# Kernel optimization log

Hardware: AMD Instinct MI355X
Metric: run time of the kernel (lower is better)

## Reference

```python
"""Hybrid autoregressive decoder trunk with interleaved + parallel token mixers.

Even layers: stick-breaking attention heads (A) and forgetting-attention heads (B) run as parallel
head groups. They share one combined input projection, whose columns are partitioned into
A:{q,k,v}, B:{q,k,v} and B's per-head forget-gate logits. Head outputs are concatenated and passed
through one output projection.
Odd layers: differential attention (C). Its two softmax maps per head both carry a T5 relative
position bias from one table shared by all layers.
Every layer: x += mixer(RMSNorm(x)); x += SwiGLU(RMSNorm(x)).
QK-norm (per-head RMSNorm of q and k) is applied in the softmax mixers B and C.
All mixers are causal; attention is swept in 128-query blocks over the causal key prefix.

Inputs: x (BATCH, SEQ, D_MODEL) float32 plus parameters from setup_inputs().
Output: (BATCH, SEQ, D_MODEL).
"""
import math
import jax, jax.numpy as jnp
from jax import lax

D_MODEL = 1024
BATCH = 16
SEQ = 2048
DEPTH = 4

HEAD_DIM = 64
N_HEADS_SB = D_MODEL // (2 * HEAD_DIM)
N_HEADS_FOX = D_MODEL // (2 * HEAD_DIM)
N_HEADS_DIFF = D_MODEL // (2 * HEAD_DIM)
DIFF_V_DIM = 2 * HEAD_DIM
D_FF = ((8 * D_MODEL + 3 * 256 - 1) // (3 * 256)) * 256
N_BUCKETS = 32
MAX_DISTANCE = 128
Q_BLOCK = 128
RMS_EPS = 1e-6

SB_WIDTH = N_HEADS_SB * HEAD_DIM
FOX_WIDTH = N_HEADS_FOX * HEAD_DIM
EVEN_IN = 3 * SB_WIDTH + 3 * FOX_WIDTH + N_HEADS_FOX
EVEN_MIX = SB_WIDTH + FOX_WIDTH
DIFF_QK = N_HEADS_DIFF * 2 * HEAD_DIM
DIFF_V = N_HEADS_DIFF * DIFF_V_DIM
DIFF_IN = 2 * DIFF_QK + DIFF_V
N_EVEN = (DEPTH + 1) // 2
N_ODD = DEPTH // 2


def rms_norm(x, g):
    xf = x.astype(jnp.float32)
    y = xf * lax.rsqrt(jnp.mean(xf * xf, axis=-1, keepdims=True) + RMS_EPS)
    return y * g.astype(jnp.float32)


def split_heads(t, n_heads, dim):
    b, s, _ = t.shape
    return t.reshape(b, s, n_heads, dim).transpose(0, 2, 1, 3)


def merge_heads(t):
    b, h, s, d = t.shape
    return t.transpose(0, 2, 1, 3).reshape(b, s, h * d)


def sweep_query_blocks(block_fn, seq_len):
    return jnp.concatenate(
        [block_fn(i * Q_BLOCK, (i + 1) * Q_BLOCK) for i in range(seq_len // Q_BLOCK)], axis=2)


def stick_breaking_attention(q, k, v):
    scale = HEAD_DIM ** -0.5

    def block(start, end):
        z = jnp.einsum('bhqd,bhkd->bhqk', q[:, :, start:end], k[:, :, :end]) * scale
        t_pos = jnp.arange(start, end)[:, None]
        s_pos = jnp.arange(end)[None, :]
        strict = s_pos < t_pos
        log_1m_beta = jnp.where(strict, jax.nn.log_sigmoid(-z), 0.0)
        between = lax.cumsum(log_1m_beta, axis=3, reverse=True) - log_1m_beta
        w = jnp.where(strict, jnp.exp(jax.nn.log_sigmoid(z) + between), 0.0)
        return jnp.einsum('bhqk,bhkd->bhqd', w, v[:, :, :end])

    return sweep_query_blocks(block, q.shape[2])


def forgetting_attention(q, k, v, log_f):
    scale = HEAD_DIM ** -0.5
    c = jnp.cumsum(log_f, axis=-1)

    def block(start, end):
        z = jnp.einsum('bhqd,bhkd->bhqk', q[:, :, start:end], k[:, :, :end]) * scale
        z = z + c[:, :, start:end, None] - c[:, :, None, :end]
        causal = jnp.arange(end)[None, :] <= jnp.arange(start, end)[:, None]
        p = jax.nn.softmax(jnp.where(causal, z, -jnp.inf), axis=-1)
        return jnp.einsum('bhqk,bhkd->bhqd', p, v[:, :, :end])

    return sweep_query_blocks(block, q.shape[2])


def t5_bucket(dist):
    max_exact = N_BUCKETS // 2
    nf = jnp.maximum(dist, 1).astype(jnp.float32)
    large = max_exact + (jnp.log(nf / max_exact) / math.log(MAX_DISTANCE / max_exact)
                         * (N_BUCKETS - max_exact)).astype(jnp.int32)
    large = jnp.minimum(large, N_BUCKETS - 1)
    return jnp.where(dist < max_exact, dist, large)


def differential_attention(q1, q2, k1, k2, v, lam, rel_bias):
    scale = HEAD_DIM ** -0.5
    table = rel_bias.astype(jnp.float32)

    def block(start, end):
        t_pos = jnp.arange(start, end)[:, None]
        s_pos = jnp.arange(end)[None, :]
        causal = s_pos <= t_pos
        bias = table[t5_bucket(jnp.maximum(t_pos - s_pos, 0))].transpose(2, 0, 1)[None]
        s1 = jnp.einsum('bhqd,bhkd->bhqk', q1[:, :, start:end], k1[:, :, :end]) * scale + bias
        s2 = jnp.einsum('bhqd,bhkd->bhqk', q2[:, :, start:end], k2[:, :, :end]) * scale + bias
        p1 = jax.nn.softmax(jnp.where(causal, s1, -jnp.inf), axis=-1)
        p2 = jax.nn.softmax(jnp.where(causal, s2, -jnp.inf), axis=-1)
        return jnp.einsum('bhqk,bhkd->bhqd', p1 - lam * p2, v[:, :, :end])

    return sweep_query_blocks(block, q1.shape[2])


def even_mixer(h, w_in, forget_b, gq, gk, w_out):
    proj = jnp.einsum('bsd,de->bse', h, w_in)
    cuts = [SB_WIDTH, 2 * SB_WIDTH, 3 * SB_WIDTH, 3 * SB_WIDTH + FOX_WIDTH,
            3 * SB_WIDTH + 2 * FOX_WIDTH, 3 * SB_WIDTH + 3 * FOX_WIDTH]
    qa, ka, va, qb, kb, vb, fg = jnp.split(proj, cuts, axis=-1)
    f32 = jnp.float32
    o_a = stick_breaking_attention(split_heads(qa, N_HEADS_SB, HEAD_DIM).astype(f32),
                                   split_heads(ka, N_HEADS_SB, HEAD_DIM).astype(f32),
                                   split_heads(va, N_HEADS_SB, HEAD_DIM).astype(f32))
    qb = rms_norm(split_heads(qb, N_HEADS_FOX, HEAD_DIM), gq)
    kb = rms_norm(split_heads(kb, N_HEADS_FOX, HEAD_DIM), gk)
    log_f = jax.nn.log_sigmoid(fg.astype(f32) + forget_b.astype(f32)).transpose(0, 2, 1)
    o_b = forgetting_attention(qb, kb, split_heads(vb, N_HEADS_FOX, HEAD_DIM).astype(f32), log_f)
    o = jnp.concatenate([merge_heads(o_a), merge_heads(o_b)], axis=-1).astype(h.dtype)
    return jnp.einsum('bse,ed->bsd', o, w_out)


def diff_mixer(h, w_in, gq, gk, lq1, lk1, lq2, lk2, subln_g, w_out, rel_bias, layer_idx):
    b, s, _ = h.shape
    proj = jnp.einsum('bsd,de->bse', h, w_in)
    q, k, v = jnp.split(proj, [DIFF_QK, 2 * DIFF_QK], axis=-1)
    q = rms_norm(q.reshape(b, s, N_HEADS_DIFF, 2, HEAD_DIM), gq)
    k = rms_norm(k.reshape(b, s, N_HEADS_DIFF, 2, HEAD_DIM), gk)
    q1, q2 = q[..., 0, :].transpose(0, 2, 1, 3), q[..., 1, :].transpose(0, 2, 1, 3)
    k1, k2 = k[..., 0, :].transpose(0, 2, 1, 3), k[..., 1, :].transpose(0, 2, 1, 3)
    v = split_heads(v, N_HEADS_DIFF, DIFF_V_DIM).astype(jnp.float32)
    lam_init = 0.8 - 0.6 * math.exp(-0.3 * layer_idx)
    f32 = jnp.float32
    lam = (jnp.exp(jnp.sum(lq1.astype(f32) * lk1.astype(f32)))
           - jnp.exp(jnp.sum(lq2.astype(f32) * lk2.astype(f32))) + lam_init)
    o = differential_attention(q1, q2, k1, k2, v, lam, rel_bias)
    o = rms_norm(o, subln_g) * (1.0 - lam_init)
    return jnp.einsum('bse,ed->bsd', merge_heads(o).astype(h.dtype), w_out)


def swiglu(h, w_gate, w_up, w_down):
    a = jnp.einsum('bsd,df->bsf', h, w_gate)
    u = jnp.einsum('bsd,df->bsf', h, w_up)
    return jnp.einsum('bsf,fd->bsd', jax.nn.silu(a) * u, w_down)


def setup_inputs(seed: int = 0) -> dict:
    key = jax.random.key(seed)
    ks = jax.random.split(key, 24)
    f32 = jnp.float32

    def dense(k, shape, fan_in):
        return jax.random.normal(k, shape, f32) * fan_in ** -0.5

    def gain(k, shape):
        return 1.0 + 0.02 * jax.random.normal(k, shape, f32)

    return {
        "x": jax.random.normal(ks[0], (BATCH, SEQ, D_MODEL), f32),
        "attn_norm_g": gain(ks[1], (DEPTH, D_MODEL)),
        "ffn_norm_g": gain(ks[2], (DEPTH, D_MODEL)),
        "even_w_in": dense(ks[3], (N_EVEN, D_MODEL, EVEN_IN), D_MODEL),
        "fox_forget_b": 3.0 + 0.5 * jax.random.normal(ks[4], (N_EVEN, N_HEADS_FOX), f32),
        "fox_q_norm_g": gain(ks[5], (N_EVEN, HEAD_DIM)),
        "fox_k_norm_g": gain(ks[6], (N_EVEN, HEAD_DIM)),
        "even_w_out": dense(ks[7], (N_EVEN, EVEN_MIX, D_MODEL), EVEN_MIX),
        "diff_w_in": dense(ks[8], (N_ODD, D_MODEL, DIFF_IN), D_MODEL),
        "diff_q_norm_g": gain(ks[9], (N_ODD, HEAD_DIM)),
        "diff_k_norm_g": gain(ks[10], (N_ODD, HEAD_DIM)),
        "diff_lambda_q1": 0.1 * jax.random.normal(ks[11], (N_ODD, HEAD_DIM), f32),
        "diff_lambda_k1": 0.1 * jax.random.normal(ks[12], (N_ODD, HEAD_DIM), f32),
        "diff_lambda_q2": 0.1 * jax.random.normal(ks[13], (N_ODD, HEAD_DIM), f32),
        "diff_lambda_k2": 0.1 * jax.random.normal(ks[14], (N_ODD, HEAD_DIM), f32),
        "diff_subln_g": gain(ks[15], (N_ODD, DIFF_V_DIM)),
        "diff_w_out": dense(ks[16], (N_ODD, DIFF_V, D_MODEL), DIFF_V),
        "rel_bias": 0.5 * jax.random.normal(ks[17], (N_BUCKETS, N_HEADS_DIFF), f32),
        "ffn_w_gate": dense(ks[18], (DEPTH, D_MODEL, D_FF), D_MODEL),
        "ffn_w_up": dense(ks[19], (DEPTH, D_MODEL, D_FF), D_MODEL),
        "ffn_w_down": dense(ks[20], (DEPTH, D_FF, D_MODEL), D_FF),
    }


def reference(x, attn_norm_g, ffn_norm_g, even_w_in, fox_forget_b, fox_q_norm_g, fox_k_norm_g,
              even_w_out, diff_w_in, diff_q_norm_g, diff_k_norm_g, diff_lambda_q1, diff_lambda_k1,
              diff_lambda_q2, diff_lambda_k2, diff_subln_g, diff_w_out, rel_bias,
              ffn_w_gate, ffn_w_up, ffn_w_down):
    for layer in range(DEPTH):
        h = rms_norm(x, attn_norm_g[layer]).astype(x.dtype)
        if layer % 2 == 0:
            e = layer // 2
            mix = even_mixer(h, even_w_in[e], fox_forget_b[e], fox_q_norm_g[e], fox_k_norm_g[e],
                             even_w_out[e])
        else:
            o = layer // 2
            mix = diff_mixer(h, diff_w_in[o], diff_q_norm_g[o], diff_k_norm_g[o],
                             diff_lambda_q1[o], diff_lambda_k1[o], diff_lambda_q2[o],
                             diff_lambda_k2[o], diff_subln_g[o], diff_w_out[o], rel_bias, layer)
        x = x + mix.astype(x.dtype)
        h = rms_norm(x, ffn_norm_g[layer]).astype(x.dtype)
        x = x + swiglu(h, ffn_w_gate[layer], ffn_w_up[layer], ffn_w_down[layer]).astype(x.dtype)
    return x
```

## Files before the change

kernel.hip:

```cpp
#include <hip/hip_runtime.h>
#include <hip/hip_cooperative_groups.h>
#include <cstdio>
#include <cstdint>
namespace cg = cooperative_groups;
__device__ __forceinline__ float xor32f(float v) { const unsigned u = __builtin_bit_cast(unsigned, v); auto rr = __builtin_amdgcn_permlane32_swap(u, u, false, false); return __builtin_bit_cast(float, rr[0] ^ rr[1] ^ u); }
template <int MASK> __device__ __forceinline__ float shx(float v) {
    if (MASK == 32) return xor32f(v);
    return __builtin_bit_cast(float, __builtin_amdgcn_ds_swizzle(__builtin_bit_cast(int, v), (MASK << 10) | 0x1f));
}
__device__ __forceinline__ float shup(float v, int lane, int o) { return __builtin_bit_cast(float, __builtin_amdgcn_ds_bpermute(((lane - o) & 63) << 2, __builtin_bit_cast(int, v))); }
__device__ __forceinline__ int opaque_tid() { int t = (int)threadIdx.x; asm volatile("" : "+v"(t)); return t; }

namespace pg8 {
#define PG8_LAS __attribute__((address_space(3)))
typedef unsigned short bf16_t;
typedef short bf16x8 __attribute__((ext_vector_type(8)));
typedef float f32x4 __attribute__((ext_vector_type(4)));
typedef unsigned u32x4 __attribute__((ext_vector_type(4)));
constexpr int BM = 256, BK = 64, HALF = 128, HTB = HALF * BK * 2  , STAGE_BYTES = 8 * HTB, NXCD = 8, WGM = 8;

__host__ __device__ __forceinline__ int lds_byte(int r, int c) { const int st = (r >> 4) * 2 + (c >> 5), rr = r & 15, cc = c & 31, ob = rr * 64 + cc * 2; return st * 1024 + (ob ^ (((ob >> 9) & 1) << 5)); }
__host__ __device__ __forceinline__ void stage_rc(int b, int& R, int& C) { const int st = b / 1024, sb = b % 1024, swz = sb ^ (((sb >> 9) & 1) << 5); R = (st >> 1) * 16 + swz / 64; C = (st & 1) * 32 + (swz % 64) / 2; }
__host__ __device__ __forceinline__ int perm32(int rho) { const int n = rho >> 4, i = rho & 15; return 8 * (i >> 2) + 4 * n + (i & 3); }

// ... 2 lines not shown

struct StaticOrder {
    int nM, nN, nwg, G, c;
    __host__ __device__ void init(int M, int N, int G_, int c_) { nM = M / BM; nN = N / BM; nwg = nM * nN; G = G_; c = c_; }
    __host__ __device__ bool next(int i, Unit& u) const {
        const long L = (long)i * G + c; if (L >= nwg) return false;
        int wgid = (int)L; { const int q = nwg / NXCD, r = nwg % NXCD, xcd = wgid % NXCD, off = wgid / NXCD; wgid = (xcd < r ? xcd * (q + 1) : r * (q + 1) + (xcd - r) * q) + off; }
        const int nig = WGM * nN, gid = wgid / nig, fm = gid * WGM, gsz = (nM - fm) < WGM ? (nM - fm) : WGM;
        u.pm = fm + ((wgid % nig) % gsz); u.pn = (wgid % nig) / gsz; return true;
    }
    __device__ __forceinline__ void a_ready(const Unit&) const {}
    __device__ __forceinline__ void done(const Unit&) const {}
};

typedef float f32x2 __attribute__((ext_vector_type(2)));
typedef __bf16 bf16x2_t __attribute__((ext_vector_type(2)));
typedef unsigned u32x2 __attribute__((ext_vector_type(2)));
__device__ __forceinline__ unsigned cvtpk(float lo, float hi) { f32x2 v = {lo, hi}; bf16x2_t b = __builtin_convertvector(v, bf16x2_t); return __builtin_bit_cast(unsigned, b); }
constexpr float RMS_EPS_F = 1e-6f;
constexpr float LOG2E_F = 1.4426950408889634f;
constexpr float C2_F = 0.125f * LOG2E_F;
__device__ __forceinline__ void load_rstd(const float* ssq, int row0, int fq, float (&rs)[2][4]) {
#pragma unroll
    for (int ai = 0; ai < 2; ++ai)
#pragma unroll
        for (int m = 0; m < 4; ++m) {
            const f32x4 v = *(const f32x4*)(ssq + (size_t)(row0 + ai * HALF + m * 16) * 16 + 4 * fq);
            float s = (v[0] + v[1]) + (v[2] + v[3]);
            s += shx<16>(s); s += shx<32>(s);
            rs[ai][m] = rsqrtf(s * (1.0f / 1024.0f) + RMS_EPS_F);
        }
}
struct EpiQKV {
    static constexpr bool PERM = true, AFTER_DRAIN = false;
    bf16_t* Q; const float* ssq; const float* gq; const float* gk; int odd;
    __device__ __forceinline__ void operator()(const f32x4 (&acc)[2][2][4][2], const Unit& u, int wr, int wc, int fr, int fq) const {
        const int buf = u.pn >> 2, pl = u.pn & 3;
        const int row0 = u.pm * BM + wr * 64 + fr;
        const int colbase = 256 * pl + 64 * wc + 8 * fq;
        bf16_t* base = Q + (size_t)buf * (size_t)(32u << 20);
        const bool norm = (buf < 2) && (odd || pl >= 2);
        const float sc = (buf == 0) ? C2_F : 1.0f;
        const float* g = gq + ((buf == 0) ? 0 : (gk - gq));
        const f32x4 one4 = (f32x4){1.f, 1.f, 1.f, 1.f};
        const float* gp = g + 8 * fq;
        const f32x4 g00 = (norm ? *(const f32x4*)(gp) : one4) * sc, g01 = (norm ? *(const f32x4*)(gp + 4) : one4) * sc;
        const f32x4 g10 = (norm ? *(const f32x4*)(gp + 32) : one4) * sc, g11 = (norm ? *(const f32x4*)(gp + 36) : one4) * sc;
        float rs[2][4]; load_rstd(ssq, row0, fq, rs);
#pragma unroll
        for (int ai = 0; ai < 2; ++ai)
#pragma unroll
            for (int m = 0; m < 4; ++m) {
                float mul = rs[ai][m];
                if (norm) {
                    float ss = 0.f;
#pragma unroll
                    for (int bj = 0; bj < 2; ++bj)
#pragma unroll
                        for (int n = 0; n < 2; ++n) { const f32x4 x = acc[ai][bj][m][n]; ss += (x[0] * x[0] + x[1] * x[1]) + (x[2] * x[2] + x[3] * x[3]); }
                    ss += shx<16>(ss); ss += shx<32>(ss);
                    mul *= rsqrtf(ss * mul * mul * (1.0f / 64.0f) + RMS_EPS_F);
                }
                bf16_t* rowp = base + (size_t)(row0 + ai * HALF + m * 16) * 1024 + colbase;
                {   const f32x4 v0 = acc[ai][0][m][0] * mul * g00, v1 = acc[ai][0][m][1] * mul * g01;
                    u32x4 w; w.x = cvtpk(v0[0], v0[1]); w.y = cvtpk(v0[2], v0[3]); w.z = cvtpk(v1[0], v1[1]); w.w = cvtpk(v1[2], v1[3]);
                    *(u32x4*)(rowp) = w; }
                {   const f32x4 v0 = acc[ai][1][m][0] * mul * g10, v1 = acc[ai][1][m][1] * mul * g11;
                    u32x4 w; w.x = cvtpk(v0[0], v0[1]); w.y = cvtpk(v0[2], v0[3]); w.z = cvtpk(v1[0], v1[1]); w.w = cvtpk(v1[2], v1[3]);
                    *(u32x4*)(rowp + 32) = w; }
            }
    }
};
struct EpiSwiGLU {
    static constexpr bool PERM = true, AFTER_DRAIN = false;
    bf16_t* H; const float* ssq;
    __device__ __forceinline__ void operator()(const f32x4 (&acc)[2][2][4][2], const Unit& u, int wr, int wc, int fr, int fq) const {
        const int row0 = u.pm * BM + wr * 64 + fr;
        const int col0 = 128 * u.pn + 32 * wc + 8 * fq;
        float rs[2][4]; load_rstd(ssq, row0, fq, rs);
#pragma unroll
        for (int ai = 0; ai < 2; ++ai)
#pragma unroll
            for (int m = 0; m < 4; ++m) {
                const float mul = rs[ai][m], nml = -mul * LOG2E_F, mul2 = mul * mul;
                float hv[8];
#pragma unroll
                for (int n = 0; n < 2; ++n)
#pragma unroll
                    for (int i = 0; i < 4; ++i) {
                        const float ag = acc[ai][0][m][n][i];
                        const float e = __builtin_amdgcn_exp2f(ag * nml);
                        hv[4 * n + i] = (ag * acc[ai][1][m][n][i]) * (mul2 * __builtin_amdgcn_rcpf(1.0f + e));
                    }
                u32x4 w; w.x = cvtpk(hv[0], hv[1]); w.y = cvtpk(hv[2], hv[3]); w.z = cvtpk(hv[4], hv[5]); w.w = cvtpk(hv[6], hv[7]);
                *(u32x4*)(H + (size_t)(row0 + ai * HALF + m * 16) * 2816 + col0) = w;
            }
    }
};
struct EpiResid {
    static constexpr bool PERM = true, AFTER_DRAIN = false;
    bf16_t* xb; float* out; float* ssq_out; int last;
    __device__ __forceinline__ void operator()(const f32x4 (&acc)[2][2][4][2], const Unit& u, int wr, int wc, int fr, int fq) const {
        const int row0 = u.pm * BM + wr * 64 + fr;
        const int col0 = u.pn * BM + wc * 32 + 8 * fq;
        u32x4 w[2][4][2];
#pragma unroll
        for (int ai = 0; ai < 2; ++ai)
#pragma unroll
            for (int m = 0; m < 4; ++m)
#pragma unroll
                for (int bj = 0; bj < 2; ++bj) w[ai][m][bj] = *(const u32x4*)(xb + (size_t)(row0 + ai * HALF + m * 16) * 1024 + col0 + bj * HALF);
#pragma unroll
        for (int ai = 0; ai < 2; ++ai)
#pragma unroll
            for (int m = 0; m < 4; ++m) {
                const int row = row0 + ai * HALF + m * 16;
                const size_t off = (size_t)row * 1024 + col0;
                float ss = 0.f;
#pragma unroll
                for (int bj = 0; bj < 2; ++bj) {
                    const u32x4 wv = w[ai][m][bj];
                    f32x4 o0 = acc[ai][bj][m][0], o1 = acc[ai][bj][m][1];
                    o0[0] += __builtin_bit_cast(float, wv.x << 16); o0[1] += __builtin_bit_cast(float, wv.x & 0xffff0000u); o0[2] += __builtin_bit_cast(float, wv.y << 16); o0[3] += __builtin_bit_cast(float, wv.y & 0xffff0000u);
                    o1[0] += __builtin_bit_cast(float, wv.z << 16); o1[1] += __builtin_bit_cast(float, wv.z & 0xffff0000u); o1[2] += __builtin_bit_cast(float, wv.w << 16); o1[3] += __builtin_bit_cast(float, wv.w & 0xffff0000u);
                    if (last) { *(f32x4*)(out + off + bj * HALF) = o0; *(f32x4*)(out + off + bj * HALF + 4) = o1; }
                    else {
                        u32x4 v; v.x = cvtpk(o0[0], o0[1]); v.y = cvtpk(o0[2], o0[3]); v.z = cvtpk(o1[0], o1[1]); v.w = cvtpk(o1[2], o1[3]);
                        *(u32x4*)(xb + off + bj * HALF) = v;
                        ss += (o0[0] * o0[0] + o0[1] * o0[1]) + (o0[2] * o0[2] + o0[3] * o0[3]) + (o1[0] * o1[0] + o1[1] * o1[1]) + (o1[2] * o1[2] + o1[3] * o1[3]);
                    }
                }
                if (!last) {
                    ss += __shfl_xor(ss, 16); ss += __shfl_xor(ss, 32);
                    if (fq == 0) ssq_out[(size_t)row * 16 + 4 * u.pn + wc] = ss;
                }
            }
    }
};
template <class Epi, class Sched, bool ALIGN_EPI = false, bool SP2 = false>
__device__ __forceinline__ void gemm_phase(PG8_LAS unsigned char* lds, const Gemm g, const Sched& S, const Epi& E) {
    const int tid = opaque_tid(), wid = __builtin_amdgcn_readfirstlane(tid >> 6), lane = tid & 63, wr = wid >> 2, wc = wid & 3, fr = lane & 15, fq = lane >> 4;
    const int K = g.K, nt = K / BK;
    unsigned voffA[2], voffB[2];
#pragma unroll
    for (int i = 0; i < 2; ++i) { int R, C; stage_rc(tid * 16 + i * 8192, R, C); const int Rb = Epi::PERM ? ((R & ~31) + perm32(R & 31)) : R;
        voffA[i] = (unsigned)(R * K + C) * 2u; voffB[i] = (unsigned)(Rb * K + C) * 2u; }
    const size_t kstep = (size_t)(BK * 2);
    const size_t hstep = (size_t)HALF * K * 2;
    const size_t tstep = 2 * hstep;
    const unsigned ldsw = (unsigned)wid * 1024u;
    const int aoff = lds_byte(wr * 64 + fr, fq * 8), boff = lds_byte(wc * 32 + fr, fq * 8);
#define PG8_SA(b, h) (((b) * 2 + (h)) * HTB)
#define PG8_SB(b, h) ((4 + (b) * 2 + (h)) * HTB)
#define PG8_STAGE(bufoff, gbase, voff) do { _Pragma("unroll") for (int _i = 0; _i < 2; ++_i) \
        __builtin_amdgcn_global_load_lds((const unsigned*)((const char*)(gbase) + (voff)[_i]), (PG8_LAS unsigned*)(lds + (bufoff) + ldsw + _i * 8192), 16, 0, 0); } while (0)
#define PG8_LDA(dst, b, h) do { _Pragma("unroll") for (int m = 0; m < 4; ++m) _Pragma("unroll") for (int k = 0; k < 2; ++k) dst[m][k] = *(const PG8_LAS bf16x8*)(lds + PG8_SA(b, h) + aoff + m * 2048 + k * 1024); } while (0)
#define PG8_LDB(dst, b, h) do { _Pragma("unroll") for (int n = 0; n < 2; ++n) _Pragma("unroll") for (int k = 0; k < 2; ++k) dst[n][k] = *(const PG8_LAS bf16x8*)(lds + PG8_SB(b, h) + boff + n * 2048 + k * 1024); } while (0)
#define PG8_MMA(ai, bj, At, Bt) do { __builtin_amdgcn_s_setprio(1); _Pragma("unroll") for (int m = 0; m < 4; ++m) _Pragma("unroll") for (int n = 0; n < 2; ++n) _Pragma("unroll") for (int k = 0; k < 2; ++k) \
        acc[ai][bj][m][n] = __builtin_amdgcn_mfma_f32_16x16x32_bf16(Bt[n][k], At[m][k], acc[ai][bj][m][n], 0, 0, 0); __builtin_amdgcn_s_setprio(0); } while (0)
#define PG8_WAIT_V(n) asm volatile("s_waitcnt vmcnt(" #n ")" ::: "memory")
#define PG8_WAIT_L(n) asm volatile("s_waitcnt lgkmcnt(" #n ")" ::: "memory")
#define PG8_BAR __builtin_amdgcn_s_barrier()
#define PG8_SCHED __builtin_amdgcn_sched_barrier(0)
    Unit cur, nxt; int ui = 0;
    if (!S.next(0, cur)) return;
    f32x4 acc[2][2][4][2];
#pragma unroll
    for (int a = 0; a < 2; ++a)
#pragma unroll
        for (int b = 0; b < 2; ++b)
#pragma unroll
            for (int m = 0; m < 4; ++m)
#pragma unroll
                for (int n = 0; n < 2; ++n) acc[a][b][m][n] = (f32x4){0.f, 0.f, 0.f, 0.f};
    bf16x8 At[4][2], B0[2][2], B1[2][2];
// ... 123 lines not shown
__device__ __forceinline__ int opaque_bx() { int b = (int)blockIdx.x; asm volatile("" : "+s"(b)); return b; }
__device__ __forceinline__ KP kparams() { KP p = (KP)__builtin_amdgcn_kernarg_segment_ptr(); asm volatile("" : "+s"(p)); return p; }
template <int CTRL> __device__ __forceinline__ float dppf(float v) { return __builtin_bit_cast(float, __builtin_amdgcn_update_dpp(0, __builtin_bit_cast(int, v), CTRL, 0xF, 0xF, true)); }
__device__ __forceinline__ float wave_sum(float v) {
    v += dppf<0xB1>(v);
    v += dppf<0x4E>(v);
    v += dppf<0x141>(v);
    v += dppf<0x140>(v);
    v += shx<16>(v); v += shx<32>(v);
    return v;
}
__device__ __forceinline__ unsigned f2bf(float f) { unsigned u = __builtin_bit_cast(unsigned, f); return (u + 0x7fffu + ((u >> 16) & 1u)) >> 16; }
__device__ __forceinline__ float bf2f(unsigned b) { return __builtin_bit_cast(float, b << 16); }

struct TrItem { const float* W; const float* g; bf16* WT; int ldw, src, K, dst, k0; };
__device__ __forceinline__ TrItem tr_decode(KP P, int it) {
    constexpr int I_IN = 16 * 96, I_O = 16 * 32, I_GU = 16 * 176, I_D = 44 * 32, I_LAYER = I_IN + I_O + I_GU + I_D;
    const int L = it / I_LAYER; int r = it % I_LAYER; const int eo = L >> 1, odd = L & 1;
    unsigned char* wl = P->ws + WS_W + (size_t)L * W_LAYER;
    TrItem d;
    if (r < I_IN) {
        const int kb = r / 96, nb = r % 96, pn = nb >> 3, q8 = nb & 7, bj = q8 >> 2, wc = q8 & 3, buf = pn >> 2;
        const int c = 256 * (pn & 3) + 64 * wc + 32 * bj;
        if (odd) { d.src = buf * 1024 + c; d.W = P->diff_w_in + (size_t)eo * DMODEL * DIFF_IN; d.ldw = DIFF_IN; }
        else { d.src = (c < 512 ? 0 : 1536) + buf * 512 + (c & 511); d.W = P->even_w_in + (size_t)eo * DMODEL * EVEN_IN; d.ldw = EVEN_IN; }
        d.g = P->attn_g + L * DMODEL; d.WT = (bf16*)(wl + W_IN); d.K = 1024; d.dst = 32 * nb; d.k0 = 64 * kb; return d;
    }
    r -= I_IN;
    if (r < I_O) {
        const int kb = r / 32, nb = r % 32;
        d.W = (odd ? P->diff_w_out : P->even_w_out) + (size_t)eo * 1024 * 1024; d.ldw = 1024; d.src = 32 * nb; d.g = nullptr; d.WT = (bf16*)(wl + W_O); d.K = 1024; d.dst = 32 * nb; d.k0 = 64 * kb; return d;
    }
    r -= I_O;
    if (r < I_GU) {
        const int kb = r / 176, nb = r % 176, pn = nb >> 3, q8 = nb & 7, bj = q8 >> 2, wc = q8 & 3;
        d.W = (bj ? P->w_up : P->w_gate) + (size_t)L * DMODEL * DFF; d.ldw = DFF; d.src = 128 * pn + 32 * wc; d.g = P->ffn_g + L * DMODEL; d.WT = (bf16*)(wl + W_GU); d.K = 1024; d.dst = 32 * nb; d.k0 = 64 * kb; return d;
    }
    r -= I_GU;
    { const int kb = r / 32, nb = r % 32;
      d.W = P->w_down + (size_t)L * DFF * DMODEL; d.ldw = 1024; d.src = 32 * nb; d.g = nullptr; d.WT = (bf16*)(wl + W_D); d.K = DFF; d.dst = 32 * nb; d.k0 = 64 * kb; return d; }
}
__device__ __forceinline__ void tr_load(const TrItem& d, float (&v)[32], f32x4& g0, f32x4& g1, int lane) {
    const float* wp = d.W + (size_t)(d.k0 + (lane >> 5)) * d.ldw + d.src + (lane & 31);
#pragma unroll
    for (int i = 0; i < 32; ++i) v[i] = wp[(size_t)(2 * i) * d.ldw];
    g0 = (f32x4){1.f, 1.f, 1.f, 1.f}; g1 = g0;
    if (d.g) { const float* gp = d.g + d.k0 + 8 * (lane & 7); g0 = *(const f32x4*)gp; g1 = *(const f32x4*)(gp + 4); }
}
__device__ __forceinline__ void tr_finish(const TrItem& d, const float (&v)[32], const f32x4 g0, const f32x4 g1, LAS float* scr, int lane) {
#pragma unroll
    for (int i = 0; i < 32; ++i) scr[(2 * i + (lane >> 5)) * 33 + (lane & 31)] = v[i];
    asm volatile("s_waitcnt lgkmcnt(0)" ::: "memory");
    const int c = lane & 7;
#pragma unroll
    for (int j = 0; j < 4; ++j) { const int n = (lane >> 3) + 8 * j; const LAS float* s = scr + (8 * c) * 33 + n;
        u32x4 o; o.x = cvtpk(s[0 * 33] * g0[0], s[1 * 33] * g0[1]); o.y = cvtpk(s[2 * 33] * g0[2], s[3 * 33] * g0[3]); o.z = cvtpk(s[4 * 33] * g1[0], s[5 * 33] * g1[1]); o.w = cvtpk(s[6 * 33] * g1[2], s[7 * 33] * g1[3]);
        *(u32x4*)(d.WT + (size_t)(d.dst + n) * d.K + d.k0 + 8 * c) = o; }
    asm volatile("s_waitcnt lgkmcnt(0)" ::: "memory");
}
__device__ __forceinline__ void p0_prologue(LAS unsigned char* lds) {
    const KP P = kparams(); const int tid = opaque_tid(), lane = tid & 63, wave = __builtin_amdgcn_readfirstlane(tid >> 6);
    LAS float* scr = (LAS float*)(lds + wave * 16384);
    const int gw = opaque_bx() * 8 + wave, NGW = 256 * 8;
    constexpr int NITEMS = DEPTH * (16 * 96 + 16 * 32 + 16 * 176 + 44 * 32);
    {   TrItem cur = tr_decode(P, gw); float v[32]; f32x4 g0, g1;
        tr_load(cur, v, g0, g1, lane);
#pragma unroll 1
        for (int it = gw; it < NITEMS; it += NGW) {
            const bool hn = it + NGW < NITEMS;
            TrItem nxt = cur; float vn[32]; f32x4 h0 = g0, h1 = g1;
#pragma unroll
            for (int i = 0; i < 32; ++i) vn[i] = 0.f;
            if (hn) { nxt = tr_decode(P, it + NGW); tr_load(nxt, vn, h0, h1, lane); }
            tr_finish(cur, v, g0, g1, scr, lane);
            cur = nxt; g0 = h0; g1 = h1;
#pragma unroll
            for (int i = 0; i < 32; ++i) v[i] = vn[i];
        }
    }
    for (int idx = gw * 64 + lane; idx < 2 * 32 * 1024; idx += NGW * 64) { const int e = idx >> 15, n = (idx >> 10) & 31, k = idx & 1023;
        const float v = n < 8 ? P->even_w_in[(size_t)e * DMODEL * EVEN_IN + (size_t)k * EVEN_IN + 3072 + n] * P->attn_g[2 * e * DMODEL + k] : 0.f;
        ((bf16*)(P->ws + WS_FGW))[idx] = (bf16)(cvtpk(v, 0.f) & 0xffffu); }
    bf16* XB = (bf16*)(P->ws + WS_XB); float* ssq = (float*)(P->ws + WS_SSQA);
    {
        f32x4 v[2][4];
#pragma unroll
        for (int rr = 0; rr < 2; ++rr) { const f32x4* xr = (const f32x4*)(P->x + (size_t)(gw + rr * NGW) * DMODEL) + lane;
#pragma unroll
            for (int j = 0; j < 4; ++j) v[rr][j] = xr[64 * j]; }
#pragma unroll 1
        for (int m0 = gw; m0 < MTOK; m0 += 2 * NGW) {
            f32x4 vn[2][4];
            const bool hn = m0 + 2 * NGW < MTOK; const int mn = hn ? m0 + 2 * NGW : m0;
#pragma unroll
            for (int rr = 0; rr < 2; ++rr) { const f32x4* xr = (const f32x4*)(P->x + (size_t)(mn + rr * NGW) * DMODEL) + lane;
#pragma unroll
                for (int j = 0; j < 4; ++j) vn[rr][j] = xr[64 * j]; }
#pragma unroll
            for (int rr = 0; rr < 2; ++rr) { const int m = m0 + rr * NGW; float s = 0.f;
                unsigned long long* o8 = (unsigned long long*)(XB + (size_t)m * DMODEL) + lane;
#pragma unroll
                for (int j = 0; j < 4; ++j) { const f32x4 x = v[rr][j]; s += (x[0] * x[0] + x[1] * x[1]) + (x[2] * x[2] + x[3] * x[3]);
                    o8[64 * j] = (unsigned long long)cvtpk(x[0], x[1]) | ((unsigned long long)cvtpk(x[2], x[3]) << 32); }
                s = wave_sum(s);
                if (lane < 16) ssq[(size_t)m * 16 + lane] = (lane == 0) ? s : 0.f; }
#pragma unroll
            for (int rr = 0; rr < 2; ++rr)
#pragma unroll
                for (int j = 0; j < 4; ++j) v[rr][j] = vn[rr][j];
        }
    }
}

__device__ __forceinline__ void fg_phase(LAS unsigned char* lds, int L) {
    const KP P = kparams(); const int tid = opaque_tid(), lane = tid & 63, wave = __builtin_amdgcn_readfirstlane(tid >> 6);
    const int e = L >> 1, r32 = lane & 31, hi = lane >> 5;
    LAS float* lf = (LAS float*)lds;
    LAS f32x4* part = (LAS f32x4*)(lds + 4096);
    LAS unsigned char* wst = lds + 8192;
    unsigned char* ws = P->ws;
    { const bf16* WF = (const bf16*)(ws + WS_FGW) + (size_t)e * 32 * 1024;
#pragma unroll
      for (int i = 0; i < 8; ++i) { const int c = tid + 512 * i, row = c >> 7, ch = c & 127; *(LAS u32x4*)(wst + row * 2064 + ch * 16) = *(const u32x4*)(WF + row * 1024 + ch * 8); } }
    const int c = opaque_bx(), b = c >> 4, chunk = c & 15, tok0 = b * SEQ + chunk * 128;
    const int tb = wave & 3, kh = wave >> 2;
    bf16x8 xf[32];
    { const bf16* xp = (const bf16*)(ws + WS_XB) + (size_t)(tok0 + 32 * tb) * DMODEL + 512 * kh; const unsigned xl = (unsigned)(r32 * 1024 + 8 * hi);
#pragma unroll
      for (int ks = 0; ks < 32; ++ks) xf[ks] = *(const bf16x8*)(xp + 16 * ks + xl); }
    __syncthreads();
    f32x16 acc;
#pragma unroll
    for (int r = 0; r < 16; ++r) acc[r] = 0.f;
    { LAS const unsigned char* wp = wst + r32 * 2064 + (512 * kh + 8 * hi) * 2;
#pragma unroll
      for (int ks = 0; ks < 32; ++ks) acc = __builtin_amdgcn_mfma_f32_32x32x16_bf16(*(const LAS bf16x8*)(wp + ks * 32), xf[ks], acc, 0, 0, 0); }
    if (kh == 1) part[tb * 64 + lane] = (f32x4){acc[0], acc[1], acc[2], acc[3]};
    __syncthreads();
    if (kh == 0) {
        const f32x4 pv = part[tb * 64 + lane];
        const int tl = 32 * tb + r32;
        const float* sq = (const float*)(ws + WS_SSQA) + (size_t)(tok0 + tl) * 16;
        const f32x4 q0 = *(const f32x4*)(sq), q1 = *(const f32x4*)(sq + 4), q2 = *(const f32x4*)(sq + 8), q3 = *(const f32x4*)(sq + 12);
        const float ssum = ((q0[0] + q0[1]) + (q0[2] + q0[3])) + ((q1[0] + q1[1]) + (q1[2] + q1[3])) + ((q2[0] + q2[1]) + (q2[2] + q2[3])) + ((q3[0] + q3[1]) + (q3[2] + q3[3]));
        const float rstd = rsqrtf(ssum * (1.0f / 1024.0f) + RMS_EPS);
        const f32x4 fb = *(const f32x4*)(P->fox_b + e * 8 + 4 * hi);
        f32x4 o;
#pragma unroll
        for (int j = 0; j < 4; ++j) { const float z = (acc[j] + pv[j]) * rstd + fb[j];
            o[j] = fminf(z, 0.f) - 0.6931471805599453f * __builtin_amdgcn_logf(1.0f + __builtin_amdgcn_exp2f(-fabsf(z) * LOG2E)); }
        *(LAS f32x4*)(lf + tl * 8 + 4 * hi) = o;
    }
    __syncthreads();
    {
        const int h = wave; const float a = lf[(2 * lane) * 8 + h], b2 = lf[(2 * lane + 1) * 8 + h]; const float s2 = a + b2; float inc = s2;
#pragma unroll
        for (int o = 1; o < 64; o <<= 1) { const float t = shup(inc, lane, o); if (lane >= o) inc += t; }
        const float exc = inc - s2;
        float* cl = (float*)(P->ws + WS_CL) + (size_t)(b * 8 + h) * SEQ + chunk * 128;
        *(float2*)(cl + 2 * lane) = make_float2(exc + a, exc + s2);
        if (lane == 63) ((float*)(P->ws + WS_TOT))[(b * 8 + h) * 16 + chunk] = inc;
    }
    __syncthreads();
}

namespace att {
constexpr int OFF_TAB = 139264, OFF_PRE = OFF_TAB + 1280, OFF_MISC = OFF_PRE + 64, ATT_LDS = OFF_MISC + 64;
__device__ __forceinline__ int crow(int r, int hi) { return (r & 3) + 8 * (r >> 2) + 4 * hi; }
__device__ __forceinline__ bf16x8 lds16(LAS const unsigned char* p) { return *(const LAS bf16x8*)p; }
__device__ __forceinline__ bf16x8 vfrag(LAS const unsigned char* p) {
    const v4i16_t lo = __builtin_amdgcn_ds_read_tr16_b64_v4i16((LAS v4i16_t*)p), hi = __builtin_amdgcn_ds_read_tr16_b64_v4i16((LAS v4i16_t*)(p + 512));
    return (bf16x8){lo[0], lo[1], lo[2], lo[3], hi[0], hi[1], hi[2], hi[3]};
}
__device__ __forceinline__ float xlane_partner(float v) {
    const unsigned u = __builtin_bit_cast(unsigned, v); auto rr = __builtin_amdgcn_permlane32_swap(u, u, false, false);
    return __builtin_bit_cast(float, rr[0] ^ rr[1] ^ u);
}
enum { MODE_SB = 0, MODE_FOX = 1, MODE_DIFF = 2 };

template <int MODE, int NDG>
__device__ __forceinline__ void tile_compute(f32x16 (&o)[4], f32x16& negm, float& m, float& thr, float& l, float& R, const bf16x8 (&qr)[4], LAS const unsigned char* ast, LAS const unsigned char* kst, LAS const unsigned char* vst,
                                             int k0, int qw0, int r32, int hi, int lane, LAS const float* dtab) {
    f32x16 p0, p1;
    LAS const unsigned char* kp = kst + r32 * 144 + hi * 16;
    {   f32x16 z;
#pragma unroll
        for (int r = 0; r < 16; ++r) z[r] = 0.f;
        const bf16x8 a0 = lds16(kp), a1 = lds16(kp + 32 * 144);
        p0 = __builtin_amdgcn_mfma_f32_32x32x16_bf16(a0, qr[0], MODE == MODE_SB ? z : negm, 0, 0, 0);
        p1 = __builtin_amdgcn_mfma_f32_32x32x16_bf16(a1, qr[0], MODE == MODE_SB ? z : negm, 0, 0, 0); }
#pragma unroll
    for (int d0 = 1; d0 < 4; ++d0) {
        const bf16x8 a0 = lds16(kp + d0 * 32), a1 = lds16(kp + 32 * 144 + d0 * 32);
        p0 = __builtin_amdgcn_mfma_f32_32x32x16_bf16(a0, qr[d0], p0, 0, 0, 0);
        p1 = __builtin_amdgcn_mfma_f32_32x32x16_bf16(a1, qr[d0], p1, 0, 0, 0);
    }
#ifdef PROBE_XMFMA
    if (MODE == MODE_DIFF) { f32x16 d0_ = p0, d1_ = p1;
#pragma unroll
        for (int d0 = 0; d0 < 4; ++d0) { d0_ = __builtin_amdgcn_mfma_f32_32x32x16_bf16(qr[d0], qr[d0], d0_, 0, 0, 0); d1_ = __builtin_amdgcn_mfma_f32_32x32x16_bf16(qr[d0], qr[d0], d1_, 0, 0, 0); }
        asm volatile("" :: "v"(d0_), "v"(d1_)); }
#endif
#ifdef PROBE_XLDS
    if (MODE == MODE_DIFF) {
#pragma unroll
        for (int d0 = 0; d0 < 4; ++d0) { const bf16x8 a0 = lds16(kp + d0 * 32 + 64 * 144), a1 = lds16(kp + 32 * 144 + d0 * 32 + 64 * 144); asm volatile("" :: "v"(a0), "v"(a1)); }
        LAS const unsigned char* vq = vst + ((lane >> 4) & 1) * 32 + (lane & 3) * 8 + (4 * hi + ((lane & 15) >> 2)) * 64;
#pragma unroll
        for (int i = 0; i < 8; ++i) { const bf16x8 vf = vfrag(vq + i * 1024); asm volatile("" :: "v"(vf)); } }
#endif
    if (MODE == MODE_FOX) {
        const bf16x8 a0 = lds16(ast + r32 * 16), a1 = lds16(ast + (32 + r32) * 16);
        const short one = hi ? (short)0 : (short)0x3F80;
        const bf16x8 qa = (bf16x8){one, one, one, 0, 0, 0, 0, 0};
        p0 = __builtin_amdgcn_mfma_f32_32x32x16_bf16(a0, qa, p0, 0, 0, 0);
        p1 = __builtin_amdgcn_mfma_f32_32x32x16_bf16(a1, qa, p1, 0, 0, 0);
    }
    if (MODE == MODE_DIFF) {
        if (k0 + 63 + 113 > qw0) {
            LAS const float* rt = dtab + (207 - (qw0 - k0 + r32 - 4 * hi));
#pragma unroll
            for (int r = 0; r < 16; ++r) { p0[r] += rt[(r & 3) + 8 * (r >> 2)]; p1[r] += rt[(r & 3) + 8 * (r >> 2) + 32]; }
        }
    } else if (k0 + 63 >= qw0) {
        const int q = qw0 + r32, kb = k0 + 4 * hi;
#pragma unroll
        for (int r = 0; r < 16; ++r) { const int kv = kb + (r & 3) + 8 * (r >> 2);
            if (MODE == MODE_SB) { if (kv >= q) p0[r] = -INFINITY; if (kv + 32 >= q) p1[r] = -INFINITY; }
            else { if (kv > q) p0[r] = -INFINITY; if (kv + 32 > q) p1[r] = -INFINITY; } }
    }
    u32x4 pw[4];
    if (MODE == MODE_SB) {
#pragma unroll
        for (int r = 0; r < 16; ++r) { p0[r] = __builtin_amdgcn_rcpf(1.0f + __builtin_amdgcn_exp2f(p0[r])); p1[r] = __builtin_amdgcn_rcpf(1.0f + __builtin_amdgcn_exp2f(p1[r])); }
        float x1[8], x0[8], GG[8], EG[8];
#pragma unroll
        for (int j = 0; j < 8; ++j) {
            const int g = j & 3; float a3, a2, a1, a0;
            if (j < 4) { a3 = p0[4 * g + 3]; a2 = p0[4 * g + 2]; a1 = p0[4 * g + 1]; a0 = p0[4 * g]; } else { a3 = p1[4 * g + 3]; a2 = p1[4 * g + 2]; a1 = p1[4 * g + 1]; a0 = p1[4 * g]; }
            x1[j] = a3 * a2; x0[j] = x1[j] * a1; const float G = x0[j] * a0;
            const float Gp = xlane_partner(G);
            GG[j] = G * Gp; EG[j] = hi ? 1.0f : Gp;
        }
        float T = R; float w[32];
#pragma unroll
        for (int j = 7; j >= 0; --j) {
            const float E = T * EG[j]; T *= GG[j];
            const int g = j & 3; float a3, a2, a1, a0;
            if (j < 4) { a3 = p0[4 * g + 3]; a2 = p0[4 * g + 2]; a1 = p0[4 * g + 1]; a0 = p0[4 * g]; } else { a3 = p1[4 * g + 3]; a2 = p1[4 * g + 2]; a1 = p1[4 * g + 1]; a0 = p1[4 * g]; }
            { const float t2 = E * a3, t1 = E * x1[j], t0 = E * x0[j];
              w[4 * j + 3] = __builtin_fmaf(-a3, E, E); w[4 * j + 2] = __builtin_fmaf(-a2, t2, t2); w[4 * j + 1] = __builtin_fmaf(-a1, t1, t1); w[4 * j] = __builtin_fmaf(-a0, t0, t0); }
        }
        R = T;
#pragma unroll
        for (int ks = 0; ks < 4; ++ks) { pw[ks].x = cvtpk(w[8 * ks], w[8 * ks + 1]); pw[ks].y = cvtpk(w[8 * ks + 2], w[8 * ks + 3]); pw[ks].z = cvtpk(w[8 * ks + 4], w[8 * ks + 5]); pw[ks].w = cvtpk(w[8 * ks + 6], w[8 * ks + 7]); }
    } else {
        float a = fmaxf(fmaxf(p0[0], p0[1]), p1[0]), b = fmaxf(fmaxf(p0[2], p0[3]), p1[1]); a = fmaxf(fmaxf(a, p1[2]), p1[3]);
#pragma unroll
        for (int r = 4; r < 16; r += 4) { a = fmaxf(fmaxf(a, p0[r]), p0[r + 1]); b = fmaxf(fmaxf(b, p0[r + 2]), p0[r + 3]); a = fmaxf(fmaxf(a, p1[r]), p1[r + 1]); b = fmaxf(fmaxf(b, p1[r + 2]), p1[r + 3]); }
        float rm = fmaxf(a, b); rm = fmaxf(rm, xlane_partner(rm));
        if (__any(rm > thr)) {
            const float d = (thr < 0.f) ? ((rm > -INFINITY) ? rm : 0.f) : fmaxf(rm, 0.f);
            m += d;
#pragma unroll
            for (int r = 0; r < 16; ++r) { p0[r] -= d; p1[r] -= d; }
            if (thr >= 0.f) { const float f = __builtin_amdgcn_exp2f(-d); l *= f;
#pragma unroll
                for (int dg = 0; dg < NDG; ++dg)
#pragma unroll
                    for (int r = 0; r < 16; ++r) o[dg][r] *= f; }
#pragma unroll
            for (int r = 0; r < 16; ++r) negm[r] = -m;
            thr = 8.0f;
        }
        float s0 = 0.f, s1 = 0.f;
#pragma unroll
        for (int r = 0; r < 16; ++r) { p0[r] = __builtin_amdgcn_exp2f(p0[r]); p1[r] = __builtin_amdgcn_exp2f(p1[r]); s0 += p0[r]; s1 += p1[r]; }
        l += s0 + s1;
        pw[0] = (u32x4){cvtpk(p0[0], p0[1]), cvtpk(p0[2], p0[3]), cvtpk(p0[4], p0[5]), cvtpk(p0[6], p0[7])};
        pw[1] = (u32x4){cvtpk(p0[8], p0[9]), cvtpk(p0[10], p0[11]), cvtpk(p0[12], p0[13]), cvtpk(p0[14], p0[15])};
        pw[2] = (u32x4){cvtpk(p1[0], p1[1]), cvtpk(p1[2], p1[3]), cvtpk(p1[4], p1[5]), cvtpk(p1[6], p1[7])};
        pw[3] = (u32x4){cvtpk(p1[8], p1[9]), cvtpk(p1[10], p1[11]), cvtpk(p1[12], p1[13]), cvtpk(p1[14], p1[15])};
    }
    LAS const unsigned char* vp = vst + ((lane >> 4) & 1) * 32 + (lane & 3) * 8 + (4 * hi + ((lane & 15) >> 2)) * 64;
#pragma unroll
    for (int ks = 0; ks < 4; ++ks)
#pragma unroll
        for (int dg = 0; dg < NDG; ++dg) {
            const bf16x8 vf = vfrag(vp + dg * 4096 + ks * 1024);
            o[dg] = __builtin_amdgcn_mfma_f32_32x32x16_bf16(vf, __builtin_bit_cast(bf16x8, pw[ks]), o[dg], 0, 0, 0);
        }
}

template <int MODE, int NDG, int VSTRIDE>
__device__ __forceinline__ void stage2_compute(f32x16 (&o)[4], f32x16& negm, float& m, float& l, const bf16x8 (&qr)[4], LAS const unsigned char* ast, LAS const unsigned char* kst, LAS const unsigned char* vst, int r32, int hi, int lane) {
    f32x16 p[4];
    LAS const unsigned char* kp = kst + r32 * 144 + hi * 16;
#pragma unroll
    for (int i = 0; i < 4; ++i) p[i] = __builtin_amdgcn_mfma_f32_32x32x16_bf16(lds16(kp + i * 32 * 144), qr[0], negm, 0, 0, 0);
#pragma unroll
    for (int d0 = 1; d0 < 4; ++d0)
#pragma unroll
        for (int i = 0; i < 4; ++i) p[i] = __builtin_amdgcn_mfma_f32_32x32x16_bf16(lds16(kp + i * 32 * 144 + d0 * 32), qr[d0], p[i], 0, 0, 0);
    if (MODE == MODE_FOX) {
        const short one = hi ? (short)0 : (short)0x3F80;
        const bf16x8 qa = (bf16x8){one, one, one, 0, 0, 0, 0, 0};
#pragma unroll
        for (int i = 0; i < 4; ++i) p[i] = __builtin_amdgcn_mfma_f32_32x32x16_bf16(lds16(ast + (32 * i + r32) * 16), qa, p[i], 0, 0, 0);
    }
    float a = fmaxf(p[0][0], p[0][1]), b = fmaxf(p[0][2], p[0][3]);
#pragma unroll
    for (int i = 0; i < 4; ++i)
#pragma unroll
        for (int r = (i == 0 ? 4 : 0); r < 16; r += 4) { a = fmaxf(fmaxf(a, p[i][r]), p[i][r + 1]); b = fmaxf(fmaxf(b, p[i][r + 2]), p[i][r + 3]); }
    float rm = fmaxf(a, b); rm = fmaxf(rm, xlane_partner(rm));
    if (__any(rm > 8.0f)) {
        const float d = fmaxf(rm, 0.f), f = __builtin_amdgcn_exp2f(-d); m += d; l *= f;
#pragma unroll
        for (int i = 0; i < 4; ++i)
#pragma unroll
            for (int r = 0; r < 16; ++r) p[i][r] -= d;
#pragma unroll
        for (int dg = 0; dg < NDG; ++dg)
#pragma unroll
            for (int r = 0; r < 16; ++r) o[dg][r] *= f;
#pragma unroll
        for (int r = 0; r < 16; ++r) negm[r] = -m;
    }
    float s0 = 0.f, s1 = 0.f;
#pragma unroll
    for (int i = 0; i < 4; ++i)
#pragma unroll
        for (int r = 0; r < 16; r += 2) { p[i][r] = __builtin_amdgcn_exp2f(p[i][r]); p[i][r + 1] = __builtin_amdgcn_exp2f(p[i][r + 1]); s0 += p[i][r]; s1 += p[i][r + 1]; }
    l += s0 + s1;
    LAS const unsigned char* vp = vst + ((lane >> 4) & 1) * 32 + (lane & 3) * 8 + (4 * hi + ((lane & 15) >> 2)) * 64;
#pragma unroll
    for (int i = 0; i < 4; ++i)
#pragma unroll
        for (int j = 0; j < 2; ++j) {
            const u32x4 pw = (u32x4){cvtpk(p[i][8 * j], p[i][8 * j + 1]), cvtpk(p[i][8 * j + 2], p[i][8 * j + 3]), cvtpk(p[i][8 * j + 4], p[i][8 * j + 5]), cvtpk(p[i][8 * j + 6], p[i][8 * j + 7])};
#pragma unroll
            for (int dg = 0; dg < NDG; ++dg) {
                const bf16x8 vf = vfrag(vp + (i >> 1) * VSTRIDE + dg * 4096 + ((i & 1) * 2 + j) * 1024);
                o[dg] = __builtin_amdgcn_mfma_f32_32x32x16_bf16(vf, __builtin_bit_cast(bf16x8, pw), o[dg], 0, 0, 0);
            }
        }
}

__device__ __forceinline__ void store_o(bf16* op, const f32x16& o, float f) {
#pragma unroll
    for (int g = 0; g < 4; ++g) { u32x2 w; w.x = cvtpk(o[4 * g] * f, o[4 * g + 1] * f); w.y = cvtpk(o[4 * g + 2] * f, o[4 * g + 3] * f); *(u32x2*)(op + 8 * g) = w; }
}

__device__ __forceinline__ void fox_phase(LAS unsigned char* lds, int L) {
    constexpr int FK = 0, FV = 18432, FA = FV + 16384, FST = FA + 2048;
    const KP P = kparams(); const int tid = opaque_tid(), lane = tid & 63, wave = __builtin_amdgcn_readfirstlane(tid >> 6);
    const int r32 = lane & 31, hi = lane >> 5;
    const int bx = opaque_bx(), vcu = (bx & 7) * 32 + (bx >> 3), xcd = vcu >> 5, grp = (vcu & 31) >> 2, mi = vcu & 3;
    unsigned char* ws = P->ws;
    const bf16* Qb = (const bf16*)(ws + WS_Q); const bf16* Kb = (const bf16*)(ws + WS_K); const bf16* Vb = (const bf16*)(ws + WS_V); bf16* Ob = (bf16*)(ws + WS_O);
    LAS float* pre = (LAS float*)(lds + OFF_PRE);
    const int kvs = tid >> 3, ch = tid & 7;
    const int klds = FK + kvs * 144 + ch * 16;
    const int vkey0 = 64 * ((2 * wave) >> 3) + 16 * ((2 * wave) & 3) + (lane >> 2), vcol0 = 32 * (((2 * wave) >> 2) & 1) + 8 * (lane & 3);
    const int vlds = FV + ((2 * wave) >> 3) * 8192 + (((2 * wave) >> 2) & 1) * 4096 + ((2 * wave) & 3) * 1024 + 16 * lane;
    for (int ui = 0; ui < 4; ++ui) {
        const int bh = xcd * 16 + (ui >> 1) * 8 + grp, b = bh >> 3, hj = bh & 7, qblk = (ui & 1) ? mi : 7 - mi;
        const int col = 512 + 64 * hj;
        const size_t tokb = (size_t)b * SEQ;
        const float* clp = (const float*)(ws + WS_CL) + (size_t)(b * 8 + hj) * SEQ;
        if (!(ui & 1)) {
            if (wave == 0) { float v = (lane < 16) ? ((const float*)(ws + WS_TOT))[(b * 8 + hj) * 16 + lane] : 0.f; float inc = v;
#pragma unroll
                for (int o = 1; o < 16; o <<= 1) { const float t = shup(inc, lane, o); if (lane >= o) inc += t; }
                if (lane < 16) pre[lane] = inc - v; }
            __syncthreads();
        }
        const int q0 = 256 * qblk, NT = 2 * qblk + 2, qw0 = q0 + 32 * wave, th = (qw0 + 31) >> 6;
        bf16x8 qr[4];
        { const bf16* qp = Qb + (tokb + qw0 + r32) * 1024 + col + 8 * hi;
#pragma unroll
          for (int d0 = 0; d0 < 4; ++d0) qr[d0] = *(const bf16x8*)(qp + 16 * d0); }
        f32x16 o[4];
#pragma unroll
        for (int dg = 0; dg < 4; ++dg)
#pragma unroll
            for (int r = 0; r < 16; ++r) o[dg][r] = 0.f;
        float m = 0.f, thr = -INFINITY, l = 0.f, R = 1.0f; f32x16 negm;
#pragma unroll
        for (int r = 0; r < 16; ++r) negm[r] = 0.f;
        u32x4 kreg[2], vreg[2]; float creg = 0.f;
#define FOX_LOAD(T) do { const bf16* kg = Kb + (tokb + 128 * (T) + kvs) * 1024 + col + 8 * ch; const bf16* vg = Vb + (tokb + 128 * (T) + vkey0) * 1024 + col + vcol0; \
        kreg[0] = *(const u32x4*)(kg); kreg[1] = *(const u32x4*)(kg + 64 * 1024); vreg[0] = *(const u32x4*)(vg); vreg[1] = *(const u32x4*)(vg + 16 * 1024); \
        if (tid < 128) creg = clp[128 * (T) + tid] + pre[(T)]; } while (0)
#define FOX_STORE(sb) do { LAS unsigned char* s_ = lds + (sb) * FST; \
        *(LAS u32x4*)(s_ + klds) = kreg[0]; *(LAS u32x4*)(s_ + klds + 64 * 144) = kreg[1]; *(LAS u32x4*)(s_ + vlds) = vreg[0]; *(LAS u32x4*)(s_ + vlds + 1024) = vreg[1]; \
        if (tid < 128) { const float v_ = -creg * LOG2E; const unsigned h_ = f2bf(v_); const float r1_ = v_ - bf2f(h_); const unsigned l_ = f2bf(r1_); const float r2_ = r1_ - bf2f(l_); const unsigned l2_ = f2bf(r2_); \
            *(LAS u32x4*)(s_ + FA + tid * 16) = (u32x4){h_ | (l_ << 16), l2_, 0u, 0u}; } } while (0)
// ... 350 lines not shown
```

Before: 4.313 ms.

## Simplify SwiGLU epilogue math, drop prefetch in norm pass, use permlane max

The SwiGLU epilogue now scales gate and up by the rstd separately and computes silu directly, instead of folding the scales together. The RMS-stat/bf16-cast prologue loses its software prefetch of the next rows and becomes a plain loop. The stick-breaking weight computation replaces its FMA form with explicit (1-a)*E products. The cross-lane max now takes fmax of both permlane32_swap outputs instead of using the xor-partner trick. These mostly trade a few instructions and registers, and the loss of prefetch may expose global load latency in the prologue.

```diff
diff --git a/kernel.hip b/kernel.hip
--- a/kernel.hip
+++ b/kernel.hip
@@ -108,15 +108,15 @@
         for (int ai = 0; ai < 2; ++ai)
 #pragma unroll
             for (int m = 0; m < 4; ++m) {
-                const float mul = rs[ai][m], nml = -mul * LOG2E_F, mul2 = mul * mul;
+                const float mul = rs[ai][m];
                 float hv[8];
 #pragma unroll
                 for (int n = 0; n < 2; ++n)
 #pragma unroll
                     for (int i = 0; i < 4; ++i) {
-                        const float ag = acc[ai][0][m][n][i];
-                        const float e = __builtin_amdgcn_exp2f(ag * nml);
-                        hv[4 * n + i] = (ag * acc[ai][1][m][n][i]) * (mul2 * __builtin_amdgcn_rcpf(1.0f + e));
+                        const float a = acc[ai][0][m][n][i] * mul, up = acc[ai][1][m][n][i] * mul;
+                        const float e = __builtin_amdgcn_exp2f(-a * LOG2E_F);
+                        hv[4 * n + i] = a * up * __builtin_amdgcn_rcpf(1.0f + e);
                     }
                 u32x4 w; w.x = cvtpk(hv[0], hv[1]); w.y = cvtpk(hv[2], hv[3]); w.z = cvtpk(hv[4], hv[5]); w.w = cvtpk(hv[6], hv[7]);
                 *(u32x4*)(H + (size_t)(row0 + ai * HALF + m * 16) * 2816 + col0) = w;
@@ -406,33 +406,20 @@
         const float v = n < 8 ? P->even_w_in[(size_t)e * DMODEL * EVEN_IN + (size_t)k * EVEN_IN + 3072 + n] * P->attn_g[2 * e * DMODEL + k] : 0.f;
         ((bf16*)(P->ws + WS_FGW))[idx] = (bf16)(cvtpk(v, 0.f) & 0xffffu); }
     bf16* XB = (bf16*)(P->ws + WS_XB); float* ssq = (float*)(P->ws + WS_SSQA);
-    {
+    for (int m0 = gw; m0 < MTOK; m0 += 2 * NGW) {
         f32x4 v[2][4];
 #pragma unroll
-        for (int rr = 0; rr < 2; ++rr) { const f32x4* xr = (const f32x4*)(P->x + (size_t)(gw + rr * NGW) * DMODEL) + lane;
+        for (int rr = 0; rr < 2; ++rr) { const f32x4* xr = (const f32x4*)(P->x + (size_t)(m0 + rr * NGW) * DMODEL) + lane;
 #pragma unroll
             for (int j = 0; j < 4; ++j) v[rr][j] = xr[64 * j]; }
-#pragma unroll 1
-        for (int m0 = gw; m0 < MTOK; m0 += 2 * NGW) {
-            f32x4 vn[2][4];
-            const bool hn = m0 + 2 * NGW < MTOK; const int mn = hn ? m0 + 2 * NGW : m0;
-#pragma unroll
-            for (int rr = 0; rr < 2; ++rr) { const f32x4* xr = (const f32x4*)(P->x + (size_t)(mn + rr * NGW) * DMODEL) + lane;
-#pragma unroll
-                for (int j = 0; j < 4; ++j) vn[rr][j] = xr[64 * j]; }
-#pragma unroll
-            for (int rr = 0; rr < 2; ++rr) { const int m = m0 + rr * NGW; float s = 0.f;
-                unsigned long long* o8 = (unsigned long long*)(XB + (size_t)m * DMODEL) + lane;
-#pragma unroll
-                for (int j = 0; j < 4; ++j) { const f32x4 x = v[rr][j]; s += (x[0] * x[0] + x[1] * x[1]) + (x[2] * x[2] + x[3] * x[3]);
-                    o8[64 * j] = (unsigned long long)cvtpk(x[0], x[1]) | ((unsigned long long)cvtpk(x[2], x[3]) << 32); }
-                s = wave_sum(s);
-                if (lane < 16) ssq[(size_t)m * 16 + lane] = (lane == 0) ? s : 0.f; }
-#pragma unroll
-            for (int rr = 0; rr < 2; ++rr)
-#pragma unroll
-                for (int j = 0; j < 4; ++j) v[rr][j] = vn[rr][j];
-        }
+#pragma unroll
+        for (int rr = 0; rr < 2; ++rr) { const int m = m0 + rr * NGW; float s = 0.f;
+            unsigned long long* o8 = (unsigned long long*)(XB + (size_t)m * DMODEL) + lane;
+#pragma unroll
+            for (int j = 0; j < 4; ++j) { const f32x4 x = v[rr][j]; s += (x[0] * x[0] + x[1] * x[1]) + (x[2] * x[2] + x[3] * x[3]);
+                o8[64 * j] = (unsigned long long)cvtpk(x[0], x[1]) | ((unsigned long long)cvtpk(x[2], x[3]) << 32); }
+            s = wave_sum(s);
+            if (lane < 16) ssq[(size_t)m * 16 + lane] = (lane == 0) ? s : 0.f; }
     }
 }
 
@@ -500,6 +487,7 @@
     const unsigned u = __builtin_bit_cast(unsigned, v); auto rr = __builtin_amdgcn_permlane32_swap(u, u, false, false);
     return __builtin_bit_cast(float, rr[0] ^ rr[1] ^ u);
 }
+__device__ __forceinline__ float xlane_max(float v) { const unsigned u = __builtin_bit_cast(unsigned, v); auto rr = __builtin_amdgcn_permlane32_swap(u, u, false, false); return fmaxf(__builtin_bit_cast(float, rr[0]), __builtin_bit_cast(float, rr[1])); }
 enum { MODE_SB = 0, MODE_FOX = 1, MODE_DIFF = 2 };
 
 template <int MODE, int NDG>
@@ -572,8 +560,7 @@
             const float E = T * EG[j]; T *= GG[j];
             const int g = j & 3; float a3, a2, a1, a0;
             if (j < 4) { a3 = p0[4 * g + 3]; a2 = p0[4 * g + 2]; a1 = p0[4 * g + 1]; a0 = p0[4 * g]; } else { a3 = p1[4 * g + 3]; a2 = p1[4 * g + 2]; a1 = p1[4 * g + 1]; a0 = p1[4 * g]; }
-            { const float t2 = E * a3, t1 = E * x1[j], t0 = E * x0[j];
-              w[4 * j + 3] = __builtin_fmaf(-a3, E, E); w[4 * j + 2] = __builtin_fmaf(-a2, t2, t2); w[4 * j + 1] = __builtin_fmaf(-a1, t1, t1); w[4 * j] = __builtin_fmaf(-a0, t0, t0); }
+            w[4 * j + 3] = (1.0f - a3) * E; w[4 * j + 2] = (1.0f - a2) * (E * a3); w[4 * j + 1] = (1.0f - a1) * (E * x1[j]); w[4 * j] = (1.0f - a0) * (E * x0[j]);
         }
         R = T;
 #pragma unroll
@@ -582,7 +569,7 @@
         float a = fmaxf(fmaxf(p0[0], p0[1]), p1[0]), b = fmaxf(fmaxf(p0[2], p0[3]), p1[1]); a = fmaxf(fmaxf(a, p1[2]), p1[3]);
 #pragma unroll
         for (int r = 4; r < 16; r += 4) { a = fmaxf(fmaxf(a, p0[r]), p0[r + 1]); b = fmaxf(fmaxf(b, p0[r + 2]), p0[r + 3]); a = fmaxf(fmaxf(a, p1[r]), p1[r + 1]); b = fmaxf(fmaxf(b, p1[r + 2]), p1[r + 3]); }
-        float rm = fmaxf(a, b); rm = fmaxf(rm, xlane_partner(rm));
+        float rm = fmaxf(a, b); rm = xlane_max(rm);
         if (__any(rm > thr)) {
             const float d = (thr < 0.f) ? ((rm > -INFINITY) ? rm : 0.f) : fmaxf(rm, 0.f);
             m += d;
@@ -637,7 +624,7 @@
     for (int i = 0; i < 4; ++i)
 #pragma unroll
         for (int r = (i == 0 ? 4 : 0); r < 16; r += 4) { a = fmaxf(fmaxf(a, p[i][r]), p[i][r + 1]); b = fmaxf(fmaxf(b, p[i][r + 2]), p[i][r + 3]); }
-    float rm = fmaxf(a, b); rm = fmaxf(rm, xlane_partner(rm));
+    float rm = fmaxf(a, b); rm = xlane_max(rm);
     if (__any(rm > 8.0f)) {
         const float d = fmaxf(rm, 0.f), f = __builtin_amdgcn_exp2f(-d); m += d; l *= f;
 #pragma unroll
```

New measurement: 4.264 ms. About the same (-1.2%).
